# Optimization experiments

Hardware: AMD Instinct MI355X
Metric: run time of the kernel (lower is better)

Reference implementation:

```python
import math
import jax
import jax.numpy as jnp
from jax import lax

D_MODEL = 2048
BATCH = 16
SEQ = 256
DEPTH = 4
DEC_BATCH = 8
DEC_SEQ = 2048
PAST_LEN = 256

GRID_W = 64
N_MIXERS = 4
EPS = 1e-6
NEG_INF = -1e30
ROPE_BASE = 10000.0
Q_BLOCK = 128

MLA_HEADS = 16
MLA_Q_RANK = 512
MLA_KV_RANK = 512
MLA_NOPE = 128
MLA_ROPE = 64
MLA_V = 128

S5_GROUP = 16
S5_GROUPS = D_MODEL // S5_GROUP
S5_STATE = 64
S5_DT_MIN = 1e-3
S5_DT_MAX = 1e-1

HY_ORDER = 2
HY_BANDS = 8
HY_EMB = 2 * HY_BANDS + 1
HY_HIDDEN = 64
HY_DECAY_TARGET = 1e-2
HY_FAST_PCT = 0.3
HY_SLOW_PCT = 1.5
HY_MIN_DECAY = math.log(1.0 / HY_DECAY_TARGET) / HY_SLOW_PCT
HY_MAX_DECAY = math.log(1.0 / HY_DECAY_TARGET) / HY_FAST_PCT

SWA_HEADS = 16
SWA_KV_HEADS = 4
SWA_GROUP = SWA_HEADS // SWA_KV_HEADS
SWA_HEAD_DIM = D_MODEL // SWA_HEADS
SWA_WINDOW = 128
SWA_BLOCK = 128

PEER_HEADS = 8
PEER_N_KEYS = 128
PEER_EXPERTS = PEER_N_KEYS * PEER_N_KEYS
PEER_KEY_DIM = 256
PEER_TOPK = 16
PEER_CHUNK = 128

F32 = jnp.float32


def _layers_using(kind):
    return len(range(kind, DEPTH, N_MIXERS))


def _rmsnorm(x, g):
    xf = x.astype(F32)
    y = xf * lax.rsqrt(jnp.mean(xf * xf, axis=-1, keepdims=True) + EPS)
    return (y * g.astype(F32)).astype(x.dtype)


def _axial_rope_tables(n_tokens, rot_dim):
    rows = n_tokens // GRID_W
    row = jnp.repeat(jnp.arange(rows, dtype=F32), GRID_W)
    col = jnp.tile(jnp.arange(GRID_W, dtype=F32), rows)
    axis_dim = rot_dim // 2
    inv = ROPE_BASE ** (-jnp.arange(0, axis_dim, 2, dtype=F32) / axis_dim)
    ang_r = row[:, None] * inv[None, :]
    ang_c = col[:, None] * inv[None, :]
    return (jnp.cos(ang_r), jnp.sin(ang_r), jnp.cos(ang_c), jnp.sin(ang_c))


def _rotate(x, cos, sin):
    x1, x2 = jnp.split(x, 2, axis=-1)
    c = cos[None, :, None, :]
    s = sin[None, :, None, :]
    return jnp.concatenate([x1 * c - x2 * s, x1 * s + x2 * c], axis=-1)


def _apply_axial_rope(x, tables):
    cr, sr, cc, sc = tables
    xf = x.astype(F32)
    a = x.shape[-1] // 2
    out = jnp.concatenate([_rotate(xf[..., :a], cr, sr), _rotate(xf[..., a:], cc, sc)], axis=-1)
    return out.astype(x.dtype)


def _blocked_attention(q, k, v, scale, sink=None):
    B, Lq, KV, G, dk = q.shape
    nb = Lq // Q_BLOCK
    qb = jnp.moveaxis(q.reshape(B, nb, Q_BLOCK, KV, G, dk), 1, 0)

    def one_block(qblk):
        s = jnp.einsum('bqngd,bknd->bngqk', qblk, k).astype(F32) * scale
        if sink is not None:
            s_sink = jnp.broadcast_to(sink.astype(F32).reshape(1, KV, G, 1, 1), s.shape[:-1] + (1,))
            s = jnp.concatenate([s, s_sink], axis=-1)
        p = jax.nn.softmax(s, axis=-1)
        if sink is not None:
            p = p[..., :-1]
        return jnp.einsum('bngqk,bknd->bqngd', p.astype(v.dtype), v)

    out = lax.map(one_block, qb)
    return jnp.moveaxis(out, 0, 1).reshape(B, Lq, -1)


def _mla_project(h, p, tables):
    B, L, _ = h.shape
    down = h @ p['w_down']
    cq = _rmsnorm(down[..., :MLA_Q_RANK], p['g_q'])
    ckv = _rmsnorm(down[..., MLA_Q_RANK:MLA_Q_RANK + MLA_KV_RANK], p['g_kv'])
    kpe = down[..., MLA_Q_RANK + MLA_KV_RANK:][:, :, None, :]
    q = (cq @ p['w_uq']).reshape(B, L, MLA_HEADS, MLA_NOPE + MLA_ROPE)
    if tables is not None:
        q = jnp.concatenate([q[..., :MLA_NOPE], _apply_axial_rope(q[..., MLA_NOPE:], tables)], axis=-1)
        kpe = _apply_axial_rope(kpe, tables)
    return q, ckv, kpe[:, :, 0, :]


def _mla_attend(q, ckv, kpe, p):
    B, Lk, _ = ckv.shape
    kv = (ckv @ p['w_ukv']).reshape(B, Lk, MLA_HEADS, MLA_NOPE + MLA_V)
    k = jnp.concatenate([kv[..., :MLA_NOPE], jnp.broadcast_to(kpe[:, :, None, :], (B, Lk, MLA_HEADS, MLA_ROPE))], axis=-1)
    v = kv[..., MLA_NOPE:]
    o = _blocked_attention(q[:, :, :, None, :], k, v, (MLA_NOPE + MLA_ROPE) ** -0.5)
    return o @ p['w_o']


def _ssm_combine(left, right):
    a_l, b_l = left
    a_r, b_r = right
    return a_l * a_r, a_r * b_l + b_r


def _s5_mixer(h, p, init_re=None, init_im=None):
    B, L, _ = h.shape
    u = (h @ p['w_in']).astype(F32)
    u_c = u.reshape(B, L, S5_GROUPS, S5_GROUP).astype(jnp.complex64)
    y = p['d'].astype(F32) * u
    finals = []
    for d in range(2):
        lam = lax.complex(p['lam_re'][d].astype(F32), p['lam_im'][d].astype(F32))
        dt = jnp.exp(p['log_dt'][d].astype(F32))[:, None]
        a_bar = jnp.exp(lam * dt)
        b_mat = lax.complex(p['b_re'][d].astype(F32), p['b_im'][d].astype(F32))
        b_bar = ((a_bar - 1.0) / lam)[..., None] * b_mat
        c_mat = lax.complex(p['c_re'][d].astype(F32), p['c_im'][d].astype(F32))
        bu = jnp.einsum('gpc,blgc->blgp', b_bar, u_c)
        if init_re is not None:
            h0 = lax.complex(init_re[:, d].astype(F32), init_im[:, d].astype(F32))
            first = L - 1 if d == 1 else 0
            bu = bu.at[:, first].add(a_bar[None] * h0)
        a_seq = jnp.broadcast_to(a_bar, (1, L) + a_bar.shape)
        _, states = lax.associative_scan(_ssm_combine, (a_seq, bu), axis=1, reverse=(d == 1))
        y = y + jnp.real(jnp.einsum('gcp,blgp->blgc', c_mat, states)).reshape(B, L, D_MODEL)
        finals.append(states[:, 0] if d == 1 else states[:, -1])
    z = jax.nn.gelu(y).astype(h.dtype)
    out = (z * jax.nn.sigmoid(z @ p['w_gate'])) @ p['w_out']
    return out, finals


def _hyena_filter_spectra(L, p):
    t = jnp.arange(L, dtype=F32) / L
    bands = jnp.arange(1, HY_BANDS + 1, dtype=F32)
    ang = 2.0 * math.pi * t[:, None] * bands[None, :]
    feats = jnp.concatenate([t[:, None], jnp.sin(ang), jnp.cos(ang)], axis=-1)
    freq = p['f_freq'].astype(F32)
    z = jnp.sin(freq[0] * (feats @ p['f_w1'].astype(F32) + p['f_b1'].astype(F32)))
    z = jnp.sin(freq[1] * (z @ p['f_w2'].astype(F32) + p['f_b2'].astype(F32)))
    filt = (z @ p['f_w3'].astype(F32)).reshape(L, 2, HY_ORDER, D_MODEL)
    filt = filt * jnp.exp(-t[:, None, None, None] * jnp.exp(p['log_decay'].astype(F32))[None])
    fwd = filt[:, 0]
    bwd = filt[1:, 1]
    two_sided = jnp.concatenate([fwd, jnp.zeros((1, HY_ORDER, D_MODEL), F32), bwd[::-1]], axis=0)
    return jnp.fft.rfft(two_sided, axis=0)


def _fft_long_conv(u, k_f, bias):
    L = u.shape[1]
    u_f = jnp.fft.rfft(u, n=2 * L, axis=1)
    y = jnp.fft.irfft(u_f * k_f[None], n=2 * L, axis=1)[:, :L]
    return y + u * bias


def _hyena_mixer(h, p):
    z = h @ p['w_in'] + p['b_in']
    zp = jnp.pad(z, ((0, 0), (1, 1), (0, 0)))
    w = p['short_w']
    z = zp[:, :-2] * w[0] + zp[:, 1:-1] * w[1] + zp[:, 2:] * w[2] + p['short_b']
    x1, x2, v = jnp.split(z.astype(F32), 3, axis=-1)
    k_f = _hyena_filter_spectra(h.shape[1], p)
    bias = p['bias'].astype(F32)
    v = x1 * _fft_long_conv(v, k_f[:, 0], bias[0])
    v = x2 * _fft_long_conv(v, k_f[:, 1], bias[1])
    return v.astype(h.dtype) @ p['w_out']


def _swa_project(h, p, tables):
    B, L, _ = h.shape
    nq = SWA_HEADS * SWA_HEAD_DIM
    nk = SWA_KV_HEADS * SWA_HEAD_DIM
    qkv = h @ p['w_qkv']
    q = qkv[..., :nq].reshape(B, L, SWA_HEADS, SWA_HEAD_DIM)
    k = qkv[..., nq:nq + nk].reshape(B, L, SWA_KV_HEADS, SWA_HEAD_DIM)
    v = qkv[..., nq + nk:].reshape(B, L, SWA_KV_HEADS, SWA_HEAD_DIM)
    if tables is not None:
        q = _apply_axial_rope(q, tables)
        k = _apply_axial_rope(k, tables)
    return q.reshape(B, L, SWA_KV_HEADS, SWA_GROUP, SWA_HEAD_DIM), k, v


def _banded_attention(q, k, v, k_ctx, v_ctx, sink, scale):
    B, L, KV, G, d = q.shape
    nb = L // SWA_BLOCK
    qb = q.reshape(B, nb, SWA_BLOCK, KV, G, d)

    def neighbourhood(t):
        tp = jnp.pad(t, ((0, 0), (SWA_BLOCK, SWA_BLOCK), (0, 0), (0, 0))).reshape(B, nb + 2, SWA_BLOCK, KV, d)
        return jnp.concatenate([tp[:, :-2], tp[:, 1:-1], tp[:, 2:]], axis=2)

    kb = neighbourhood(k)
    vb = neighbourhood(v)
    qpos = jnp.arange(L).reshape(nb, SWA_BLOCK)
    kpos = (jnp.arange(nb)[:, None] - 1) * SWA_BLOCK + jnp.arange(3 * SWA_BLOCK)[None, :]
    valid = ((jnp.abs(qpos[:, :, None] - kpos[:, None, :]) <= SWA_WINDOW)
             & (kpos[:, None, :] >= 0) & (kpos[:, None, :] < L))
    s_loc = jnp.einsum('bnqhgd,bnkhd->bnhgqk', qb, kb).astype(F32) * scale
    s_loc = jnp.where(valid[None, :, None, None], s_loc, NEG_INF)
    s_ctx = jnp.einsum('bnqhgd,bkhd->bnhgqk', qb, k_ctx).astype(F32) * scale
    s_sink = jnp.broadcast_to(sink.astype(F32).reshape(1, 1, KV, G, 1, 1), s_loc.shape[:-1] + (1,))
    p = jax.nn.softmax(jnp.concatenate([s_loc, s_ctx, s_sink], axis=-1), axis=-1)
    n_loc = 3 * SWA_BLOCK
    n_ctx = k_ctx.shape[1]
    o = (jnp.einsum('bnhgqk,bnkhd->bnqhgd', p[..., :n_loc].astype(v.dtype), vb)
         + jnp.einsum('bnhgqk,bkhd->bnqhgd', p[..., n_loc:n_loc + n_ctx].astype(v.dtype), v_ctx))
    return o.reshape(B, L, KV * G * d)


# ... rest of the reference not shown
```

## Files before the change

### kernel.hip

```cpp
#include <hip/hip_runtime.h>
#include <cstdio>
#include <cstdint>
#define MK_PER_PHASE 0
namespace pg8 {
#define PG8_LAS __attribute__((address_space(3)))
typedef unsigned short bf16_t;
typedef short bf16x8 __attribute__((ext_vector_type(8)));
typedef float f32x4 __attribute__((ext_vector_type(4)));
typedef unsigned u32x4 __attribute__((ext_vector_type(4)));
constexpr int BM = 256, BK = 64, HALF = 128, HTB = HALF * BK * 2  , STAGE_BYTES = 8 * HTB, NXCD = 8, WGM = 8;

__host__ __device__ __forceinline__ int lds_byte(int r, int c) { const int st = (r >> 4) * 2 + (c >> 5), rr = r & 15, cc = c & 31, ob = rr * 64 + cc * 2; return st * 1024 + (ob ^ (((ob >> 9) & 1) << 5)); }
__host__ __device__ __forceinline__ void stage_rc(int b, int& R, int& C) { const int st = b / 1024, sb = b % 1024, swz = sb ^ (((sb >> 9) & 1) << 5); R = (st >> 1) * 16 + swz / 64; C = (st & 1) * 32 + (swz % 64) / 2; }
__host__ __device__ __forceinline__ int perm32(int rho) { const int n = rho >> 4, i = rho & 15; return 8 * (i >> 2) + 4 * n + (i & 3); }

struct Unit { int pm, pn, arow, half; };
struct Gemm { const bf16_t* A; const bf16_t* Bt; int M, N, K; };

struct StaticOrder {
    int nM, nN, nwg, G, c;
    __host__ __device__ void init(int M, int N, int G_, int c_) { nM = M / BM; nN = N / BM; nwg = nM * nN; G = G_; c = c_; }
    __host__ __device__ int remap(int wgid) const { const int q = nwg / NXCD, r = nwg % NXCD, xcd = wgid % NXCD, off = wgid / NXCD; return (xcd < r ? xcd * (q + 1) : r * (q + 1) + (xcd - r) * q) + off; }
    __host__ __device__ void decode(int wgid, Unit& u) const {
        const int nig = WGM * nN, gid = wgid / nig, fm = gid * WGM, gsz = (nM - fm) < WGM ? (nM - fm) : WGM;
// ... 1108 lines not shown
    if constexpr (ROLL && HY_USE_TOUCH) { if (dnext >= 0) { HY_TOUCH(tc1, ZT + (size_t)(4096 + dnext) * T + tokbase, NB * L * 2 / 128, 0); HY_TOUCH(tc1, ZT + (size_t)dnext * T + tokbase, NB * L * 2 / 128, NB * L * 2 / 128);
        HY_TOUCH(tc2, Fg + (size_t)dnext * (size_t)(2 * L), 2 * L * 2 / 128, 0); } }
    HY_CONV(XS);
    sink ^= tc1 ^ tc2;
    { const float bias1 = bias[2048 + d];
      if (fr < NB) {
#pragma unroll
        for (int i = 0; i < TPW; ++i) { const int t0 = HY_T0(i) + 4 * fq;
            const u32x2 x2 = *(const LDSP u32x2*)(VS + fr * VSROW + t0 * 2), v1 = *(const LDSP u32x2*)(XS + fr * VSROW + t0 * 2);
            u32x2 w; w.x = pk_bf16(bf_lo(x2.x) * (acc[i][0] + bias1 * bf_lo(v1.x)), bf_hi(x2.x) * (acc[i][1] + bias1 * bf_hi(v1.x)));
            w.y = pk_bf16(bf_lo(x2.y) * (acc[i][2] + bias1 * bf_lo(v1.y)), bf_hi(x2.y) * (acc[i][3] + bias1 * bf_hi(v1.y)));
            *(u32x2*)(VOT + (size_t)d * T + tokbase + fr * L + t0) = w; } } }
    __syncthreads();
#undef HY_TOUCH
#undef HY_LD
#undef HY_LDW
#undef HY_ST
#undef HY_FLD
#undef HY_FST
#undef HY_FENCE
#undef HY_PINW
#undef HY_PINF
#undef HY_CONV
#undef HY_AFRAG
#undef HY_T0
}
__device__ __forceinline__ void hy_conv_phase(LDSP unsigned char* lds, const bf16_t* ZT, const bf16_t* F, const float* short_w, const float* short_b, const float* bias, bf16_t* VOT, unsigned* sinkp) {
    unsigned sink = 0u;
    for (int u = blockIdx.x; u < 2048 + 512; u += gridDim.x) {
        if (u < 2048) hy_conv_unit<8, 2048, true, 8>(lds, u, TC, ZT, F + (size_t)2 * 2048 * 512, short_w, short_b, bias, VOT, u + (int)gridDim.x < 2048 ? u + (int)gridDim.x : -1, sink);
        else hy_conv_unit<16, 256, false, 2>(lds, 4 * (u - 2048), 0, ZT, F, short_w, short_b, bias, VOT, -1, sink);
    }
    if (sink == 0x9e3779b9u) *sinkp = sink;
}
__device__ __forceinline__ void transpose_phase(LDSP unsigned char* lds, const bf16_t* __restrict__ VOT, bf16_t* __restrict__ VO) {
    constexpr int NTB = 8, TSZ = 64 * 66;
    LDSP bf16_t* tiles = (LDSP bf16_t*)lds;
    const int tid = threadIdx.x;
    for (int t0 = blockIdx.x * NTB; t0 < 32 * 320; t0 += gridDim.x * NTB) {
        u32x4 v[NTB];
        { const int r = tid >> 3, part = tid & 7;
#pragma unroll
          for (int i = 0; i < NTB; ++i) { const int t = t0 + i, d0 = (t & 31) * 64, k0 = (t >> 5) * 64; v[i] = *(const u32x4*)(VOT + (size_t)(d0 + r) * T + k0 + part * 8); }
#pragma unroll
          for (int i = 0; i < NTB; ++i) { LDSP bf16_t* dst = tiles + i * TSZ + r * 66 + part * 8;
            dst[0] = (bf16_t)(v[i].x & 0xffff); dst[1] = (bf16_t)(v[i].x >> 16); dst[2] = (bf16_t)(v[i].y & 0xffff); dst[3] = (bf16_t)(v[i].y >> 16);
            dst[4] = (bf16_t)(v[i].z & 0xffff); dst[5] = (bf16_t)(v[i].z >> 16); dst[6] = (bf16_t)(v[i].w & 0xffff); dst[7] = (bf16_t)(v[i].w >> 16); } }
        __syncthreads();
        { const int tok = tid >> 3, part = tid & 7;
#pragma unroll
          for (int i = 0; i < NTB; ++i) { const int t = t0 + i, d0 = (t & 31) * 64, k0 = (t >> 5) * 64; unsigned e[8];
#pragma unroll
            for (int j = 0; j < 8; ++j) e[j] = tiles[i * TSZ + (part * 8 + j) * 66 + tok];
            u32x4 w; w.x = e[0] | (e[1] << 16); w.y = e[2] | (e[3] << 16); w.z = e[4] | (e[5] << 16); w.w = e[6] | (e[7] << 16);
            *(u32x4*)(VO + (size_t)(k0 + tok) * D + d0 + part * 8) = w; } }
        __syncthreads();
    }
}

__device__ __forceinline__ unsigned f2sort(float f) { const unsigned u = __float_as_uint(f); return u ^ ((u >> 31) ? 0xffffffffu : 0x80000000u); }
__device__ __forceinline__ float sort2f(unsigned s) { return __uint_as_float((s & 0x80000000u) ? (s ^ 0x80000000u) : ~s); }
__device__ __forceinline__ unsigned umax4(unsigned v) { const unsigned a = __shfl_xor(v, 16); v = v > a ? v : a; const unsigned b = __shfl_xor(v, 32); return v > b ? v : b; }

template <int N> __device__ __forceinline__ void bitonic_sort_desc(unsigned (&v)[N]) {
#pragma unroll
    for (int k = 2; k <= N; k <<= 1)
#pragma unroll
        for (int j = k >> 1; j > 0; j >>= 1)
#pragma unroll
            for (int i = 0; i < N; ++i) { const int l = i ^ j;
                if (l > i) { const unsigned x = v[i], y = v[l], mx = x > y ? x : y, mn = x > y ? y : x; if ((i & k) == 0) { v[i] = mx; v[l] = mn; } else { v[i] = mn; v[l] = mx; } } }
}
__device__ __forceinline__ void merge_top16(unsigned (&v)[16], int xr) {
    unsigned c[16];
#pragma unroll
    for (int i = 0; i < 16; ++i) { const unsigned p = (unsigned)__shfl_xor((int)v[15 - i], xr); c[i] = v[i] > p ? v[i] : p; }
#pragma unroll
    for (int j = 8; j > 0; j >>= 1)
#pragma unroll
        for (int i = 0; i < 16; ++i) { const int l = i ^ j; if (l > i) { const unsigned x = c[i], y = c[l]; c[i] = x > y ? x : y; c[l] = x > y ? y : x; } }
#pragma unroll
    for (int i = 0; i < 16; ++i) v[i] = c[i];
}
__device__ __forceinline__ void cvt_table_i4(const float* __restrict__ src, unsigned char* __restrict__ dst, float* __restrict__ scale_inv, int row_lo, int nrows);
__device__ __forceinline__ void cvt_table_fp4(const float* __restrict__ src, unsigned char* __restrict__ dst, float* __restrict__ scale_inv, int row_lo, int nrows);
__device__ __forceinline__ void peer_select_phase(LDSP unsigned char* lds, const bf16_t* __restrict__ PQ, const bf16_t* __restrict__ KEYS  , int* __restrict__ EID, float* __restrict__ GATE,
        int next_layer = -1, const float* __restrict__ cu = nullptr, const float* __restrict__ cv = nullptr, unsigned char* __restrict__ tu = nullptr, unsigned char* __restrict__ tv = nullptr, float* __restrict__ tsc = nullptr) {
    constexpr int KR = 272;
    const int tid = threadIdx.x, lane = tid & 63, wave = tid >> 6, fr = lane & 15, fq = lane >> 4;
    const int h = blockIdx.x & 7, rk = blockIdx.x >> 3, nblk = ((int)gridDim.x - h + 7) >> 3, tstride = nblk * 8;
    for (int c = tid; c < 256 * 16; c += NTH) { const int row = c >> 4, part = c & 15; *(LDSP u32x4*)(lds + row * KR + part * 16) = *(const u32x4*)(KEYS + ((size_t)(h * 2) * 128 + row) * 128 + part * 8); }
    __syncthreads();
#define PS_CONVERT() do { if (next_layer >= 0) { cvt_table_i4(cu, tu, tsc, next_layer * 16384, (next_layer + 1) * 16384); cvt_table_fp4(cv, tv, tsc + 4 * 16384, next_layer * 16384, (next_layer + 1) * 16384); } } while (0)
    LDSP int* wsc = (LDSP int*)(lds + 69632 + wave * 2048) + fr * 32;
    int tg = rk * 8 + wave;
    bf16x8 qf[2][4];
    if (tg < T / 16) {
#pragma unroll
        for (int pp = 0; pp < 2; ++pp)
#pragma unroll
            for (int ks = 0; ks < 4; ++ks) qf[pp][ks] = *(const bf16x8*)(PQ + (size_t)(tg * 16 + fr) * D + h * 256 + pp * 128 + 32 * ks + 8 * fq);
    }
    for (; tg < T / 16; tg += tstride) {
        const int tok = tg * 16 + fr;
        f32x4 acc[2][8];
#pragma unroll
        for (int pp = 0; pp < 2; ++pp) {
#pragma unroll
            for (int nt = 0; nt < 8; ++nt) acc[pp][nt] = (f32x4){0.f, 0.f, 0.f, 0.f};
#pragma unroll
            for (int ks = 0; ks < 4; ++ks)
#pragma unroll
                for (int nt = 0; nt < 8; ++nt) { const bf16x8 kf = *(const LDSP bf16x8*)(lds + (pp * 128 + 16 * nt + fr) * KR + (32 * ks + 8 * fq) * 2);
                    acc[pp][nt] = __builtin_amdgcn_mfma_f32_16x16x32_bf16(kf, qf[pp][ks], acc[pp][nt], 0, 0, 0); }
        }
        { const int tgn = tg + tstride < T / 16 ? tg + tstride : tg;
#pragma unroll
          for (int pp = 0; pp < 2; ++pp)
#pragma unroll
              for (int ks = 0; ks < 4; ++ks) qf[pp][ks] = *(const bf16x8*)(PQ + (size_t)(tgn * 16 + fr) * D + h * 256 + pp * 128 + 32 * ks + 8 * fq); }
        unsigned top[2][16];
#pragma unroll
        for (int pp = 0; pp < 2; ++pp) {
            unsigned key[32];
#pragma unroll
            for (int nt = 0; nt < 8; ++nt)
#pragma unroll
                for (int j = 0; j < 4; ++j) key[nt * 4 + j] = (f2sort(acc[pp][nt][j]) & ~127u) | (unsigned)(16 * nt + 4 * fq + j);
            bitonic_sort_desc<32>(key);
#pragma unroll
            for (int i = 0; i < 16; ++i) top[pp][i] = key[i];
            merge_top16(top[pp], 16); merge_top16(top[pp], 32);
        }
        if (fq == 0) {
#pragma unroll
            for (int i = 0; i < 16; ++i) { wsc[i] = (int)(top[0][i] & 127u); wsc[16 + i] = (int)(top[1][i] & 127u); }
        }
        float sA[4];
#pragma unroll
        for (int i = 0; i < 4; ++i) { const unsigned t0 = top[0][4 * i], t1 = top[0][4 * i + 1], t2 = top[0][4 * i + 2], t3 = top[0][4 * i + 3];
            sA[i] = sort2f((fq == 0 ? t0 : fq == 1 ? t1 : fq == 2 ? t2 : t3) & ~127u); }
        unsigned cand[16];
#pragma unroll
        for (int bb = 0; bb < 16; ++bb) cand[bb] = (f2sort(sA[0] + sort2f(top[1][bb] & ~127u)) & ~255u) | (unsigned)(fq << 4) | (unsigned)(15 - bb);
#pragma unroll
        for (int k = 0; k < 5; ++k) {
            const int i = k < 3 ? 1 : k == 3 ? 2 : 3, bb = k < 3 ? k : 0;
            unsigned x = (f2sort(sA[i] + sort2f(top[1][bb] & ~127u)) & ~255u) | (unsigned)((fq + 4 * i) << 4) | (unsigned)(15 - bb);
#pragma unroll
            for (int j = 0; j < 16; ++j) { const unsigned c0 = cand[j], mx = c0 > x ? c0 : x, mn = c0 > x ? x : c0; cand[j] = mx; x = mn; }
        }
        merge_top16(cand, 16); merge_top16(cand, 32);
        WAVE_SYNC();
        float es[16], sum = 0.f; int ids[16];
        const float v0 = sort2f(cand[0] & ~255u);
#pragma unroll
        for (int r = 0; r < 16; ++r) { const unsigned w = cand[r]; es[r] = __expf(sort2f(w & ~255u) - v0); sum += es[r];
            ids[r] = wsc[(w >> 4) & 15u] * 128 + wsc[16 + 15 - (int)(w & 15u)]; }
        const float inv = 1.f / sum;
        if (fq == 0) {
            int* ep = EID + (size_t)tok * 128 + 2 * h; float* gp = GATE + (size_t)tok * 128 + 2 * h;
#pragma unroll
            for (int r = 0; r < 16; ++r) { ep[(r & 7) * 16 + (r >> 3)] = ids[r]; gp[(r & 7) * 16 + (r >> 3)] = es[r] * inv; }
        }
        WAVE_SYNC();
    }
    PS_CONVERT();
#undef PS_CONVERT
}

#define PG_FENCE() do { asm volatile("" ::: "memory"); __builtin_amdgcn_sched_barrier(0); } while (0)
#define PE_ISSUE(buf_, tab_, ev_) do { _Pragma("unroll") for (int li_ = 0; li_ < 16; ++li_) { \
        const unsigned e_ = (unsigned)ev_[li_ >> 2][li_ & 3]; buf_[li_] = *(const u32x4*)((tab_) + (size_t)(e_ * 128u + sub16)); } } while (0)
#define PE_LOADE(ev_, n_) do { const int t_ = PE_TOK(n_); const u32x4* ep_ = (const u32x4*)(EID + (size_t)t_ * 128 + grp * 16); ev_[0] = ep_[0]; ev_[1] = ep_[1]; ev_[2] = ep_[2]; ev_[3] = ep_[3]; } while (0)
#define PE_TOK(n_) (((n_) < ntok ? t0 + (n_) * tstride : t0))

__device__ __forceinline__ void peer_u_phase(const unsigned* __restrict__ X8, const float* __restrict__ SX, const unsigned char* __restrict__ TU, const int* __restrict__ EID, bf16_t* __restrict__ PA) {
    const int lane = threadIdx.x & 63, wave = threadIdx.x >> 6, grp = lane >> 3, sub = lane & 7;
    const int vx = blockIdx.x & 7, rk = blockIdx.x >> 3, nblk = ((int)gridDim.x - vx + 7) >> 3, tstride = nblk * 8, t0 = rk * 8 + wave;
    const int ntok = t0 < T ? (T - t0 + tstride - 1) / tstride : 0, npair = (ntok + 1) >> 1;
    {
        const int s = vx;
        const unsigned char* tab = TU + (size_t)s * 16384 * 128 + 16 * sub;
        const unsigned* xb8 = X8 + 64 * s + 8 * sub;
        bf16_t* pab = PA + (size_t)s * T * 128 + grp * 16;
        u32x4 b0[16], b1[16], xa0, xb0, xa1, xb1, ev[4], evn[4];
        float sx0, sx1;
        int p_[16], xs_;
#define PU_ISSUE_Q(buf_, ev_, q_) do { _Pragma("unroll") for (int li_ = 4 * (q_); li_ < 4 * (q_) + 4; ++li_) { \
        const unsigned e_ = (unsigned)ev_[li_ >> 2][li_ & 3]; buf_[li_] = *(const u32x4*)(tab + (size_t)(e_ * 128u)); } } while (0)
#define PU_ISSUE(buf_, ev_) do { PU_ISSUE_Q(buf_, ev_, 0); PU_ISSUE_Q(buf_, ev_, 1); PU_ISSUE_Q(buf_, ev_, 2); PU_ISSUE_Q(buf_, ev_, 3); } while (0)
#define PU_LOADX(xa_, xb_, sx_, n_) do { const int t_ = PE_TOK(n_); xa_ = *(const u32x4*)(xb8 + (size_t)t_ * 512); xb_ = *(const u32x4*)(xb8 + (size_t)t_ * 512 + 4); sx_ = SX[t_]; } while (0)
#define PU_D4(w_, xlo_, xhi_, a_) do { a_ = __builtin_amdgcn_sdot4((int)((w_) & 0x0f0f0f0fu), (int)(xlo_), a_, false); a_ = __builtin_amdgcn_sdot4((int)(((w_) >> 4) & 0x0f0f0f0fu), (int)(xhi_), a_, false); } while (0)
#define PU_BEGIN(xa_, xb_) do { \
            xs_ = __builtin_amdgcn_sdot4(0x01010101, (int)xa_.x, 0, false); xs_ = __builtin_amdgcn_sdot4(0x01010101, (int)xa_.y, xs_, false); \
            xs_ = __builtin_amdgcn_sdot4(0x01010101, (int)xa_.z, xs_, false); xs_ = __builtin_amdgcn_sdot4(0x01010101, (int)xa_.w, xs_, false); \
            xs_ = __builtin_amdgcn_sdot4(0x01010101, (int)xb_.x, xs_, false); xs_ = __builtin_amdgcn_sdot4(0x01010101, (int)xb_.y, xs_, false); \
            xs_ = __builtin_amdgcn_sdot4(0x01010101, (int)xb_.z, xs_, false); xs_ = __builtin_amdgcn_sdot4(0x01010101, (int)xb_.w, xs_, false); xs_ *= -8; } while (0)
#define PU_ROWS(buf_, xa_, xb_, q_) do { _Pragma("unroll") for (int li_ = 4 * (q_); li_ < 4 * (q_) + 4; ++li_) { const u32x4 q4_ = buf_[li_]; int a_ = xs_; \
                PU_D4(q4_.x, xa_.x, xa_.y, a_); PU_D4(q4_.y, xa_.z, xa_.w, a_); PU_D4(q4_.z, xb_.x, xb_.y, a_); PU_D4(q4_.w, xb_.z, xb_.w, a_); p_[li_] = a_; } } while (0)
#define PU_END(sx_, n_) do { \
            int v8_[8], v4_[4], v2_[2]; \
            _Pragma("unroll") for (int i_ = 0; i_ < 8; ++i_) { const bool up_ = sub & 4; const int keep_ = up_ ? p_[i_ + 8] : p_[i_], send_ = up_ ? p_[i_] : p_[i_ + 8]; v8_[i_] = keep_ + dpp_i<0x141>(send_); } \
            _Pragma("unroll") for (int i_ = 0; i_ < 4; ++i_) { const bool up_ = sub & 2; const int keep_ = up_ ? v8_[i_ + 4] : v8_[i_], send_ = up_ ? v8_[i_] : v8_[i_ + 4]; v4_[i_] = keep_ + dpp_i<0x4E>(send_); } \
            _Pragma("unroll") for (int i_ = 0; i_ < 2; ++i_) { const bool up_ = sub & 1; const int keep_ = up_ ? v4_[i_ + 2] : v4_[i_], send_ = up_ ? v4_[i_] : v4_[i_ + 2]; v2_[i_] = keep_ + dpp_i<0xB1>(send_); } \
            f32x2 r_ = {(float)v2_[0] * sx_, (float)v2_[1] * sx_}; \
            if ((n_) < ntok) { const int lb_ = 2 * (sub & 1) + 4 * ((sub >> 1) & 1) + 8 * ((sub >> 2) & 1); *(unsigned*)(pab + (size_t)(t0 + (n_) * tstride) * 128 + lb_) = pk_bf16(r_.x, r_.y); } \
            asm volatile("" : "+v"(r_) :: "memory"); } while (0)
#define PU_KEEP(dst_, src_) do { dst_[0] = src_[0]; dst_[1] = src_[1]; dst_[2] = src_[2]; dst_[3] = src_[3]; } while (0)
#define PU_STEP(bc_, xac_, xbc_, sxc_, bn_, xan_, xbn_, sxn_, n_) do { \
            PU_BEGIN(xac_, xbc_); \
            PE_LOADE(evn, (n_) + 2); PU_ISSUE_Q(bn_, ev, 0); PG_FENCE(); PU_ROWS(bc_, xac_, xbc_, 0); PG_FENCE(); \
            PU_ISSUE_Q(bn_, ev, 1); PG_FENCE(); PU_ROWS(bc_, xac_, xbc_, 1); PG_FENCE(); \
            PU_ISSUE_Q(bn_, ev, 2); PG_FENCE(); PU_ROWS(bc_, xac_, xbc_, 2); PG_FENCE(); \
            PU_ISSUE_Q(bn_, ev, 3); PU_LOADX(xan_, xbn_, sxn_, (n_) + 1); PG_FENCE(); PU_ROWS(bc_, xac_, xbc_, 3); PU_END(sxc_, n_); PU_KEEP(ev, evn); PG_FENCE(); } while (0)
        if (ntok > 0) {
            PE_LOADE(ev, 0); PU_ISSUE(b0, ev); PU_LOADX(xa0, xb0, sx0, 0); PE_LOADE(ev, 1);
#pragma unroll 1
            for (int pr = 0; pr < npair; ++pr) {
                const int n = 2 * pr;
                PU_STEP(b0, xa0, xb0, sx0, b1, xa1, xb1, sx1, n);
                PU_STEP(b1, xa1, xb1, sx1, b0, xa0, xb0, sx0, n + 1);
            }
        }
#undef PU_STEP
#undef PU_KEEP
#undef PU_END
#undef PU_ROWS
#undef PU_BEGIN
#undef PU_ISSUE_Q
#undef PU_D4
#undef PU_LOADX
#undef PU_ISSUE
    }
}

__device__ __forceinline__ void peer_act_phase(const bf16_t* __restrict__ PA, const int* __restrict__ EID, const float* __restrict__ USC, const float* __restrict__ VSC, float* GATE, float* __restrict__ ISC) {
    const int n4 = T * 128 / 4, stride = gridDim.x * NTH;
    for (int i = blockIdx.x * NTH + threadIdx.x; i < n4; i += stride) {
        f32x4 acc = (f32x4){0.f, 0.f, 0.f, 0.f};
#pragma unroll
        for (int s = 0; s < 8; ++s) { const u32x2 p = *(const u32x2*)(PA + (size_t)s * T * 128 + (size_t)i * 4); acc += (f32x4){bf_lo(p.x), bf_hi(p.x), bf_lo(p.y), bf_hi(p.y)}; }
        const u32x4 e = *(const u32x4*)(EID + (size_t)i * 4); const f32x4 g = *(const f32x4*)(GATE + (size_t)i * 4);
        f32x4 w;
        w[0] = gelu_tanh(acc[0] * USC[e.x]) * g[0] * VSC[e.x]; w[1] = gelu_tanh(acc[1] * USC[e.y]) * g[1] * VSC[e.y];
        w[2] = gelu_tanh(acc[2] * USC[e.z]) * g[2] * VSC[e.z]; w[3] = gelu_tanh(acc[3] * USC[e.w]) * g[3] * VSC[e.w];
        float mx = fmaxf(fmaxf(fabsf(w[0]), fabsf(w[1])), fmaxf(fabsf(w[2]), fabsf(w[3])));
        mx = fmaxf(mx, __shfl_xor(mx, 1)); mx = fmaxf(mx, __shfl_xor(mx, 2)); mx = fmaxf(mx, __shfl_xor(mx, 4)); mx = fmaxf(mx, __shfl_xor(mx, 8)); mx = fmaxf(mx, __shfl_xor(mx, 16));
        const unsigned ex = __float_as_uint(mx) >> 23; const float sc = __uint_as_float((254u - ex) << 23);
        u32x4 o;
#pragma unroll
        for (int j = 0; j < 4; ++j) o[j] = (e[j] & 0xffffu) | ((unsigned)__builtin_bit_cast(unsigned short, (_Float16)(w[j] * sc)) << 16);
        *(u32x4*)(GATE + (size_t)i * 4) = o;
        if ((threadIdx.x & 31) == 0) ISC[i >> 5] = __uint_as_float(ex << 23);
    }
}

__device__ __forceinline__ void peer_v_phase(const unsigned char* __restrict__ TV, const int* __restrict__ EID  , const float* __restrict__ ISC, const float* __restrict__ g2  , const bf16_t* X, bf16_t* Xw) {
    const int lane = threadIdx.x & 63, wave = threadIdx.x >> 6, grp = lane >> 3, sub = lane & 7; const unsigned sub16 = 16u * sub;
    const int vx = blockIdx.x & 7, rk = blockIdx.x >> 3, nblk = ((int)gridDim.x - vx + 7) >> 3, tstride = nblk * 8, t0 = rk * 8 + wave;
    const int ntok = t0 < T ? (T - t0 + tstride - 1) / tstride : 0, npair = (ntok + 1) >> 1;
    {
        const int s = vx;
        const unsigned char* tab = TV + (size_t)s * 16384 * 128;
        const int colb = 256 * s + 32 * sub + 4 * grp;
        u32x4 b0[16], b1[16], ev[4], evn[4];
        u32x4 e0[4], e1[4]; u32x2 xo0, xo1; float is0, is1; f32x4 gg0, gg1;
#define PV_ISSUE_Q(buf_, ev_, q_) do { _Pragma("unroll") for (int li_ = 4 * (q_); li_ < 4 * (q_) + 4; ++li_) { \
            const unsigned e_ = (unsigned)ev_[li_ >> 2][li_ & 3] & 0xffffu; buf_[li_] = *(const u32x4*)(tab + (size_t)(e_ * 128u + sub16)); } } while (0)
#define PV_KEEP(keep_, ev_) do { keep_[0] = ev_[0]; keep_[1] = ev_[1]; keep_[2] = ev_[2]; keep_[3] = ev_[3]; } while (0)
#define PV_ISSUE(buf_, keep_, ev_) do { PV_ISSUE_Q(buf_, ev_, 0); PV_ISSUE_Q(buf_, ev_, 1); PV_ISSUE_Q(buf_, ev_, 2); PV_ISSUE_Q(buf_, ev_, 3); PV_KEEP(keep_, ev_); } while (0)
#define PV_LOADX(xo_, is_, gg_, n_) do { const int t_ = PE_TOK(n_); xo_ = *(const u32x2*)(X + (size_t)t_ * D + colb); is_ = ISC[t_]; gg_ = *(const f32x4*)(g2 + (size_t)cond_of(t_) * 4 * 12288 + colb); } while (0)
#define PV_CVT(w_, s_) __builtin_bit_cast(h2_t, __builtin_amdgcn_cvt_scalef32_pk_f16_fp4((w_), 1.0f, s_))
#define PV_DW(w_, o0_, o1_, o2_, o3_) do { o0_ = __builtin_elementwise_fma(PV_CVT(w_, 0), w2_, o0_); o1_ = __builtin_elementwise_fma(PV_CVT(w_, 1), w2_, o1_); \
            o2_ = __builtin_elementwise_fma(PV_CVT(w_, 2), w2_, o2_); o3_ = __builtin_elementwise_fma(PV_CVT(w_, 3), w2_, o3_); } while (0)
        h2_t o_[16];
#define PV_BEGIN() do { _Pragma("unroll") for (int j_ = 0; j_ < 16; ++j_) o_[j_] = (h2_t){(_Float16)0.f, (_Float16)0.f}; } while (0)
#define PV_ROWS(buf_, wv_, q_) do { _Pragma("unroll") for (int li_ = 4 * (q_); li_ < 4 * (q_) + 4; ++li_) { const u32x4 q4_ = buf_[li_]; unsigned ww_ = wv_[li_ >> 2][li_ & 3]; asm volatile("" : "+v"(ww_));   \
                const _Float16 wk_ = __builtin_bit_cast(h2_t, ww_).y; const h2_t w2_ = {wk_, wk_}; \
                PV_DW(q4_.x, o_[0], o_[1], o_[2], o_[3]); PV_DW(q4_.y, o_[4], o_[5], o_[6], o_[7]); PV_DW(q4_.z, o_[8], o_[9], o_[10], o_[11]); PV_DW(q4_.w, o_[12], o_[13], o_[14], o_[15]); } } while (0)
#define PV_END(xo_, isc_, gg_, n_) do { \
            h2_t v8_[8], v4_[4], v2_[2]; \
            _Pragma("unroll") for (int i_ = 0; i_ < 8; ++i_) v8_[i_] = xsum32h(o_[i_], o_[i_ + 8]); \
            _Pragma("unroll") for (int i_ = 0; i_ < 4; ++i_) v4_[i_] = xsum16h(v8_[i_], v8_[i_ + 4]); \
            _Pragma("unroll") for (int i_ = 0; i_ < 2; ++i_) { const bool up_ = grp & 1; const h2_t keep_ = up_ ? v4_[i_ + 2] : v4_[i_], send_ = up_ ? v4_[i_] : v4_[i_ + 2]; \
                v2_[i_] = keep_ + __builtin_bit_cast(h2_t, dpp_i<0x128>(__builtin_bit_cast(int, send_))); } \
            f32x4 r_ = {(float)v2_[0].x, (float)v2_[0].y, (float)v2_[1].x, (float)v2_[1].y}; r_ = r_ * isc_; \
            if ((n_) < ntok) { const int t_ = t0 + (n_) * tstride; const f32x4 g_ = gg_; \
                const f32x4 xf_ = {bf_lo(xo_.x), bf_hi(xo_.x), bf_lo(xo_.y), bf_hi(xo_.y)}; const f32x4 y_ = xf_ + g_ * r_; u32x2 yo_; yo_.x = pk_bf16(y_[0], y_[1]); yo_.y = pk_bf16(y_[2], y_[3]); *(u32x2*)(Xw + (size_t)t_ * D + colb) = yo_; } \
            asm volatile("" : "+v"(r_) :: "memory"); } while (0)
#define PV_STEP(bc_, ec_, xoc_, isc_, ggc_, bn_, en_, xon_, isn_, ggn_, n_) do { \
            PV_BEGIN(); \
            PE_LOADE(evn, (n_) + 2); PV_ISSUE_Q(bn_, ev, 0); PG_FENCE(); PV_ROWS(bc_, ec_, 0); PG_FENCE(); \
            PV_ISSUE_Q(bn_, ev, 1); PG_FENCE(); PV_ROWS(bc_, ec_, 1); PG_FENCE(); \
            PV_ISSUE_Q(bn_, ev, 2); PG_FENCE(); PV_ROWS(bc_, ec_, 2); PG_FENCE(); \
            PV_ISSUE_Q(bn_, ev, 3); PV_KEEP(en_, ev); PV_LOADX(xon_, isn_, ggn_, (n_) + 1); PG_FENCE(); PV_ROWS(bc_, ec_, 3); PV_END(xoc_, isc_, ggc_, n_); PV_KEEP(ev, evn); PG_FENCE(); } while (0)
        if (ntok > 0) {
            PE_LOADE(ev, 0); PV_ISSUE(b0, e0, ev); PV_LOADX(xo0, is0, gg0, 0); PE_LOADE(ev, 1);
#pragma unroll 1
            for (int pr = 0; pr < npair; ++pr) {
                const int n = 2 * pr;
                PV_STEP(b0, e0, xo0, is0, gg0, b1, e1, xo1, is1, gg1, n);
                PV_STEP(b1, e1, xo1, is1, gg1, b0, e0, xo0, is0, gg0, n + 1);
            }
        }
#undef PV_STEP
#undef PV_END
#undef PV_ROWS
#undef PV_BEGIN
#undef PV_KEEP
#undef PV_ISSUE_Q
#undef PV_DW
#undef PV_CVT
#undef PV_LOADX
#undef PV_ISSUE
    }
}
#undef PE_TOK
#undef PE_LOADE
#undef PE_ISSUE


__device__ __forceinline__ void cvt_table_i4(const float* __restrict__ src, unsigned char* __restrict__ dst, float* __restrict__ scale_inv, int row_lo, int nrows  ) {
    const int lane = threadIdx.x & 63, gw = row_lo + blockIdx.x * 8 + (threadIdx.x >> 6), nw = gridDim.x * 8;
    f32x4 vn[8];
    if (gw < nrows) {
#pragma unroll
        for (int q = 0; q < 8; ++q) vn[q] = __builtin_nontemporal_load((const f32x4*)(src + (size_t)gw * 2048 + 256 * q + 4 * lane)); }
    for (int row = gw; row < nrows; row += nw) {
        f32x4 v[8]; float mx = 0.f, ss = 0.f;
#pragma unroll
        for (int q = 0; q < 8; ++q) v[q] = vn[q];
        { const int rn = row + nw < nrows ? row + nw : row;
#pragma unroll
          for (int q = 0; q < 8; ++q) vn[q] = __builtin_nontemporal_load((const f32x4*)(src + (size_t)rn * 2048 + 256 * q + 4 * lane)); }
        asm volatile("" ::: "memory"); __builtin_amdgcn_sched_barrier(0);
#pragma unroll
        for (int q = 0; q < 8; ++q) { mx = fmaxf(mx, fmaxf(fmaxf(fabsf(v[q][0]), fabsf(v[q][1])), fmaxf(fabsf(v[q][2]), fabsf(v[q][3])))); ss += v[q][0] * v[q][0] + v[q][1] * v[q][1] + v[q][2] * v[q][2] + v[q][3] * v[q][3]; }
        mx = fmaxf(mx, __shfl_xor(mx, 32)); mx = fmaxf(mx, __shfl_xor(mx, 16)); mx = fmaxf(mx, __shfl_xor(mx, 8)); mx = fmaxf(mx, __shfl_xor(mx, 4)); mx = fmaxf(mx, __shfl_xor(mx, 2)); mx = fmaxf(mx, __shfl_xor(mx, 1));
        ss = wave_sum(ss);
        float step = fminf(0.36f * sqrtf(ss * (1.f / 2048.f)), mx * (1.f / 7.f)); if (!(step > 0.f)) step = 1.f;
        const float sc = 1.f / step;
        const int layer = row >> 14, e = row & 16383;
#pragma unroll
        for (int q = 0; q < 8; ++q) {
            unsigned nib = 0u;
#pragma unroll
            for (int j = 0; j < 4; ++j) { int qi = (int)rintf(v[q][j] * sc); qi = qi < -7 ? -7 : qi > 7 ? 7 : qi; nib |= (unsigned)(qi + 8) << (8 * j); }
            const unsigned other = (unsigned)__shfl_xor((int)nib, 1);
            if ((lane & 1) == 0) *(unsigned*)(dst + (((size_t)layer * 8 + q) * 16384 + e) * 128 + 4 * (lane >> 1)) = nib | (other << 4); }
        if (lane == 0) scale_inv[row] = step;
    }
}

__device__ __forceinline__ void cvt_table_fp4(const float* __restrict__ src, unsigned char* __restrict__ dst, float* __restrict__ scale_inv, int row_lo, int nrows  ) {
    const int lane = threadIdx.x & 63, gw = row_lo + blockIdx.x * 8 + (threadIdx.x >> 6), nw = gridDim.x * 8;
    f32x4 vn[8];
    if (gw < nrows) {
#pragma unroll
        for (int q = 0; q < 8; ++q) vn[q] = __builtin_nontemporal_load((const f32x4*)(src + (size_t)gw * 2048 + 256 * q + 4 * lane)); }
    for (int row = gw; row < nrows; row += nw) {
        f32x4 v[8]; float mx = 0.f, ss = 0.f;
#pragma unroll
        for (int q = 0; q < 8; ++q) v[q] = vn[q];
        { const int rn = row + nw < nrows ? row + nw : row;
#pragma unroll
          for (int q = 0; q < 8; ++q) vn[q] = __builtin_nontemporal_load((const f32x4*)(src + (size_t)rn * 2048 + 256 * q + 4 * lane)); }
        asm volatile("" ::: "memory"); __builtin_amdgcn_sched_barrier(0);
#pragma unroll
        for (int q = 0; q < 8; ++q) { mx = fmaxf(mx, fmaxf(fmaxf(fabsf(v[q][0]), fabsf(v[q][1])), fmaxf(fabsf(v[q][2]), fabsf(v[q][3])))); ss += v[q][0] * v[q][0] + v[q][1] * v[q][1] + v[q][2] * v[q][2] + v[q][3] * v[q][3]; }
        mx = fmaxf(mx, __shfl_xor(mx, 32)); mx = fmaxf(mx, __shfl_xor(mx, 16)); mx = fmaxf(mx, __shfl_xor(mx, 8)); mx = fmaxf(mx, __shfl_xor(mx, 4)); mx = fmaxf(mx, __shfl_xor(mx, 2)); mx = fmaxf(mx, __shfl_xor(mx, 1));
        ss = wave_sum(ss);
        float unit = fminf(0.48f * sqrtf(ss * (1.f / 2048.f)), mx * (1.f / 6.f)); if (!(unit > 0.f)) unit = 1.f;
        const float sc = 1.f / unit;
        const int layer = row >> 14, e = row & 16383;
#pragma unroll
        for (int q = 0; q < 8; ++q) {
            const float c0 = fminf(fmaxf(v[q][0] * sc, -6.f), 6.f), c1 = fminf(fmaxf(v[q][1] * sc, -6.f), 6.f), c2 = fminf(fmaxf(v[q][2] * sc, -6.f), 6.f), c3 = fminf(fmaxf(v[q][3] * sc, -6.f), 6.f);
            unsigned p = 0u;
            p = __builtin_amdgcn_cvt_scalef32_pk_fp4_f32(p, c0, c1, 1.0f, 0); p = __builtin_amdgcn_cvt_scalef32_pk_fp4_f32(p, c2, c3, 1.0f, 1);
            const unsigned other = (unsigned)__shfl_xor((int)p, 1);
            if ((lane & 1) == 0) *(unsigned*)(dst + (((size_t)layer * 8 + q) * 16384 + e) * 128 + 4 * (lane >> 1)) = (p & 0xffffu) | (other << 16); }
        if (lane == 0) scale_inv[row] = unit;
    }
}

#ifndef MK_PER_PHASE
#define MK_PER_PHASE 0
#endif
constexpr int N_PHASES = 47;
#ifndef DUP
#define DUP 0
#endif
struct Args { const float* in[N_IN]; float* out; unsigned char* ws; int lo, hi; };
static_assert(sizeof(Args) == (N_IN + 2) * 8 + 8, "Args has padding");

template <int LAYER>
__device__ __forceinline__ void peer_phases(int sub, LDSP unsigned char* lds, const Args& a, float* mod) {
    unsigned char* ws = a.ws; unsigned char* scr = ws + WS_SCR;
    bf16_t* X = (bf16_t*)(ws + WS_X); bf16_t* H = (bf16_t*)(ws + WS_H);
    const unsigned char* TU = ws + WS_UT + (size_t)LAYER * 16384 * (D / 2); const unsigned char* TV = ws + WS_VTAB + (size_t)LAYER * 16384 * (D / 2);
    const float* USC = (const float*)(ws + WS_TSC) + LAYER * 16384; const float* VSC = (const float*)(ws + WS_TSC) + (4 + LAYER) * 16384;
    int* EID = (int*)(ws + WS_EID); float* GATE = (float*)(ws + WS_GATE); bf16_t* PA = (bf16_t*)(scr + SC_PA);
    if (sub == 0) norm_phase<true>(nullptr, nullptr, X, a.in[I_N2G] + LAYER * D, mod + LAYER * 12288 + 6144, nullptr, (unsigned*)(scr + SC_X8), (float*)(scr + SC_SX));
    else if (sub == 1) run_gemm_i8_tok(lds, scr + SC_X8, ws + WS_PEERQ + (size_t)LAYER * D * D, 2048,
                                    FStoreBf16Scaled{(bf16_t*)(scr + SC_PQ), D, (const float*)(scr + SC_SX), (const float*)(ws + WS_PEERQ + 4 * (size_t)2048 * 2048) + LAYER * 2048});
    else if (sub == 2) peer_select_phase(lds, (const bf16_t*)(scr + SC_PQ), (const bf16_t*)(ws + WS_PKEYS) + (size_t)LAYER * 16 * 128 * 128, EID, GATE,
                                            LAYER < 3 ? LAYER + 1 : -1, a.in[I_PU], a.in[I_PV], ws + WS_UT, ws + WS_VTAB, (float*)(ws + WS_TSC));
    else if (sub == 3) { if (DUP & 1) peer_u_phase((const unsigned*)(scr + SC_X8), (const float*)(scr + SC_SX), TU, EID, PA); peer_u_phase((const unsigned*)(scr + SC_X8), (const float*)(scr + SC_SX), TU, EID, PA); }
    else if (sub == 4) peer_act_phase(PA, EID, USC, VSC, GATE, (float*)(scr + SC_ISC));
    else { if (DUP & 1) peer_v_phase(TV, (const int*)GATE, (const float*)(scr + SC_ISC), mod + LAYER * 12288 + 10240, X, (bf16_t*)(scr + 300 * MB)); peer_v_phase(TV, (const int*)GATE, (const float*)(scr + SC_ISC), mod + LAYER * 12288 + 10240, X, X); }
}

template <int PH>
__global__ void __launch_bounds__(NTH, 2) mk_fwd(Args a) {
    extern __shared__ __attribute__((aligned(16))) unsigned char lds_raw[];
    LDSP unsigned char* lds = (LDSP unsigned char*)lds_raw;
    unsigned char* ws = a.ws; unsigned char* scr = ws + WS_SCR;
    float* mod = (float*)(ws + WS_MOD); float* rope = (float*)(ws + WS_ROPE);
    bf16_t* X = (bf16_t*)(ws + WS_X); bf16_t* H = (bf16_t*)(ws + WS_H);
    const float* xp = a.in[I_XP]; const float* xs = a.in[I_XS];
    volatile LAS unsigned* xbw = (volatile LAS unsigned*)(lds + LDS_BYTES - 16);
    if (threadIdx.x == 0) { xbw[0] = 0u; xbw[1] = 0u; xbw[2] = 0u; xbw[3] = 0u; }
    __syncthreads();
    XcdBarrier bar; bar.bar = (unsigned*)(ws + WS_CTL); bar.x = 0; bar.st = xbw;
    if (!MK_PER_PHASE) bar = xcd_barrier_post((unsigned*)(ws + WS_CTL), xbw);
    const int lo = a.lo, hi = a.hi;
#ifndef ONLY
#define ONLY -1
#endif
#ifndef STOP_AFTER
#define STOP_AFTER 46
#endif
#define IN(k) ((PH < 0 || PH == (k)) && (ONLY < 0 || ONLY == (k)) && ((k) <= STOP_AFTER || (k) == 46) && lo <= (k) && (k) < hi)
#ifndef SEAMX
#define SEAMX 1
#endif
#define SEAM(k) do { if (!MK_PER_PHASE && IN((k) + 1)) { xcd_barrier(bar); if (SEAMX > 1) xcd_barrier(bar); } } while (0)

    if (IN(0)) {
#ifndef P0REP
#define P0REP 0
#endif
#define P0R(i) for (int rep_ = 0; rep_ < (((P0REP) >> (i)) & 1 ? 2 : 1); ++rep_)
        P0R(0) mod_phase(lds, a.in[I_CCTX], a.in[I_C], a.in[I_MODW], a.in[I_MODB], mod);
        rope_tables(rope);
        P0R(1) hy_filter_phase(lds, a.in[I_HFW1], a.in[I_HFB1], a.in[I_HFFREQ], a.in[I_HFW2], a.in[I_HFB2], a.in[I_HFW3], a.in[I_HLD], (bf16_t*)(ws + WS_HYF));
        P0R(2) cvt_transpose_all((LDSP float*)lds, a.in, ws);
        P0R(3) cvt_transpose_i8(lds, a.in[I_PWQ], ws + WS_PEERQ, (float*)(ws + WS_PEERQ + 4 * (size_t)2048 * 2048), 4);
        cvt_direct(a.in[I_PKEYS], (bf16_t*)(ws + WS_PKEYS), (size_t)4 * 16 * 128 * 128);
        P0R(4) { cvt_table_i4(a.in[I_PU], ws + WS_UT, (float*)(ws + WS_TSC), 0, 16384);
                 cvt_table_fp4(a.in[I_PV], ws + WS_VTAB, (float*)(ws + WS_TSC) + 4 * 16384, 0, 16384); }
        SEAM(0);
    }
    if (IN(1)) { norm_phase<false>(xp, xs, nullptr, a.in[I_N1G], mod, H); SEAM(1); }
    if (IN(2)) { run_gemm(lds, H, (const bf16_t*)(ws + WS_WDOWN), T, 1280, D, FStoreBf16{(bf16_t*)(scr + SC_DOWN), 1280}); SEAM(2); }
    if (IN(3)) { mla_rows_phase((const bf16_t*)(scr + SC_DOWN), a.in[I_MGQ], a.in[I_MGKV], a.in[I_CCKV], a.in[I_CKPE], rope, (bf16_t*)(scr + SC_CQ), (bf16_t*)(scr + SC_CKV), (bf16_t*)(scr + SC_KPE),
                                a.out + OUT_CKV, a.out + OUT_KPE); SEAM(3); }
    if (IN(4)) {
        run_gemm(lds, (const bf16_t*)(scr + SC_CQ), (const bf16_t*)(ws + WS_WUQ), T, 3072, 512, FMlaQ{(bf16_t*)(scr + SC_MQ), rope});
        run_gemm(lds, (const bf16_t*)(scr + SC_CKV), (const bf16_t*)(ws + WS_WUK), NKEY, 2048, 512, FStoreBf16{(bf16_t*)(scr + SC_KN), 2048});
        run_gemm(lds, (const bf16_t*)(ws + WS_WUV), (const bf16_t*)(scr + SC_CKV), 2048, NKEY, 512, FStoreBf16{(bf16_t*)(scr + SC_MVT), NKEY});
        SEAM(4); }
    if (IN(5)) { if (DUP & 4) attn_phase<0>(lds, (const bf16_t*)(scr + SC_MQ), (const bf16_t*)(scr + SC_KN), (const bf16_t*)(scr + SC_KPE), (const bf16_t*)(scr + SC_MVT), (bf16_t*)(scr + SC_MO), nullptr);
        attn_phase<0>(lds, (const bf16_t*)(scr + SC_MQ), (const bf16_t*)(scr + SC_KN), (const bf16_t*)(scr + SC_KPE), (const bf16_t*)(scr + SC_MVT), (bf16_t*)(scr + SC_MO), nullptr); SEAM(5); }
    if (IN(6)) { run_gemm_tok(lds, (const bf16_t*)(scr + SC_MO), (const bf16_t*)(ws + WS_WOMLA), D, FResidIn{xp, xs, X, mod + 0 * 12288 + 4096}); SEAM(6); }
// ... 102 lines not shown
```

Measured before the change: 6.978 ms.

## Interleave next-layer PEER table quantization into the expert-select loop

The quantization of the next layer's U/V expert tables to int4/fp4 used to run after the PEER top-k selection loop. It is now split into per-row steps, and each step is issued inside the selection loop: the row is loaded, then converted one step later, so the global loads overlap with the sort and merge compute. Any rows left over are drained after the loop. The cost is extra register pressure from holding a row buffer across the selection loop, which could reduce occupancy or cause spills in an already heavy function.

```diff
diff --git a/kernel.hip b/kernel.hip
--- a/kernel.hip
+++ b/kernel.hip
@@ -1214,8 +1214,8 @@
 #pragma unroll
     for (int i = 0; i < 16; ++i) v[i] = c[i];
 }
-__device__ __forceinline__ void cvt_table_i4(const float* __restrict__ src, unsigned char* __restrict__ dst, float* __restrict__ scale_inv, int row_lo, int nrows);
-__device__ __forceinline__ void cvt_table_fp4(const float* __restrict__ src, unsigned char* __restrict__ dst, float* __restrict__ scale_inv, int row_lo, int nrows);
+__device__ __forceinline__ void cvt_row_i4(const f32x4 (&v)[8], int row, unsigned char* __restrict__ dst, float* __restrict__ scale_inv, int lane);
+__device__ __forceinline__ void cvt_row_fp4(const f32x4 (&v)[8], int row, unsigned char* __restrict__ dst, float* __restrict__ scale_inv, int lane);
 __device__ __forceinline__ void peer_select_phase(LDSP unsigned char* lds, const bf16_t* __restrict__ PQ, const bf16_t* __restrict__ KEYS  , int* __restrict__ EID, float* __restrict__ GATE,
         int next_layer = -1, const float* __restrict__ cu = nullptr, const float* __restrict__ cv = nullptr, unsigned char* __restrict__ tu = nullptr, unsigned char* __restrict__ tv = nullptr, float* __restrict__ tsc = nullptr) {
     constexpr int KR = 272;
@@ -1223,7 +1223,15 @@
     const int h = blockIdx.x & 7, rk = blockIdx.x >> 3, nblk = ((int)gridDim.x - h + 7) >> 3, tstride = nblk * 8;
     for (int c = tid; c < 256 * 16; c += NTH) { const int row = c >> 4, part = c & 15; *(LDSP u32x4*)(lds + row * KR + part * 16) = *(const u32x4*)(KEYS + ((size_t)(h * 2) * 128 + row) * 128 + part * 8); }
     __syncthreads();
-#define PS_CONVERT() do { if (next_layer >= 0) { cvt_table_i4(cu, tu, tsc, next_layer * 16384, (next_layer + 1) * 16384); cvt_table_fp4(cv, tv, tsc + 4 * 16384, next_layer * 16384, (next_layer + 1) * 16384); } } while (0)
+    f32x4 cr[8]; int cj = 0;
+    const int cgw = __builtin_amdgcn_readfirstlane((int)blockIdx.x * 8 + wave), cnw = (int)gridDim.x * 8, cper = (16384 + cnw - 1) / cnw, cnit = next_layer >= 0 ? 2 * cper : 0;
+#define CV_OK(j_) ((j_) < cnit && cgw + ((j_) % cper) * cnw < 16384)
+#define CV_ROW(j_) (next_layer * 16384 + cgw + ((j_) % cper) * cnw)
+#define CV_ISSUE(j_) do { if (CV_OK(j_)) { const float* sp_ = ((j_) / cper ? cv : cu) + (size_t)CV_ROW(j_) * 2048 + 4 * lane; \
+        _Pragma("unroll") for (int q_ = 0; q_ < 8; ++q_) cr[q_] = __builtin_nontemporal_load((const f32x4*)(sp_ + 256 * q_)); } } while (0)
+#define CV_FINISH(j_) do { if (CV_OK(j_)) { if ((j_) / cper) cvt_row_fp4(cr, CV_ROW(j_), tv, tsc + 4 * 16384, lane); else cvt_row_i4(cr, CV_ROW(j_), tu, tsc, lane); } } while (0)
+#define CV_STEP() do { CV_FINISH(cj); ++cj; CV_ISSUE(cj); } while (0)
+    CV_ISSUE(0);
     LDSP int* wsc = (LDSP int*)(lds + 69632 + wave * 2048) + fr * 32;
     int tg = rk * 8 + wave;
     bf16x8 qf[2][4];
@@ -1263,6 +1271,7 @@
 #pragma unroll
             for (int i = 0; i < 16; ++i) top[pp][i] = key[i];
             merge_top16(top[pp], 16); merge_top16(top[pp], 32);
+            CV_STEP();
         }
         if (fq == 0) {
 #pragma unroll
@@ -1295,10 +1304,15 @@
 #pragma unroll
             for (int r = 0; r < 16; ++r) { ep[(r & 7) * 16 + (r >> 3)] = ids[r]; gp[(r & 7) * 16 + (r >> 3)] = es[r] * inv; }
         }
+        CV_STEP();
         WAVE_SYNC();
     }
-    PS_CONVERT();
-#undef PS_CONVERT
+    while (cj < cnit) CV_STEP();
+#undef CV_STEP
+#undef CV_FINISH
+#undef CV_ISSUE
+#undef CV_ROW
+#undef CV_OK
 }
 
 #define PG_FENCE() do { asm volatile("" ::: "memory"); __builtin_amdgcn_sched_barrier(0); } while (0)
@@ -1453,20 +1467,8 @@
 #undef PE_ISSUE
 
 
-__device__ __forceinline__ void cvt_table_i4(const float* __restrict__ src, unsigned char* __restrict__ dst, float* __restrict__ scale_inv, int row_lo, int nrows  ) {
-    const int lane = threadIdx.x & 63, gw = row_lo + blockIdx.x * 8 + (threadIdx.x >> 6), nw = gridDim.x * 8;
-    f32x4 vn[8];
-    if (gw < nrows) {
-#pragma unroll
-        for (int q = 0; q < 8; ++q) vn[q] = __builtin_nontemporal_load((const f32x4*)(src + (size_t)gw * 2048 + 256 * q + 4 * lane)); }
-    for (int row = gw; row < nrows; row += nw) {
-        f32x4 v[8]; float mx = 0.f, ss = 0.f;
-#pragma unroll
-        for (int q = 0; q < 8; ++q) v[q] = vn[q];
-        { const int rn = row + nw < nrows ? row + nw : row;
-#pragma unroll
-          for (int q = 0; q < 8; ++q) vn[q] = __builtin_nontemporal_load((const f32x4*)(src + (size_t)rn * 2048 + 256 * q + 4 * lane)); }
-        asm volatile("" ::: "memory"); __builtin_amdgcn_sched_barrier(0);
+__device__ __forceinline__ void cvt_row_i4(const f32x4 (&v)[8], int row, unsigned char* __restrict__ dst, float* __restrict__ scale_inv, int lane) {
+        float mx = 0.f, ss = 0.f;
 #pragma unroll
         for (int q = 0; q < 8; ++q) { mx = fmaxf(mx, fmaxf(fmaxf(fabsf(v[q][0]), fabsf(v[q][1])), fmaxf(fabsf(v[q][2]), fabsf(v[q][3])))); ss += v[q][0] * v[q][0] + v[q][1] * v[q][1] + v[q][2] * v[q][2] + v[q][3] * v[q][3]; }
         mx = fmaxf(mx, __shfl_xor(mx, 32)); mx = fmaxf(mx, __shfl_xor(mx, 16)); mx = fmaxf(mx, __shfl_xor(mx, 8)); mx = fmaxf(mx, __shfl_xor(mx, 4)); mx = fmaxf(mx, __shfl_xor(mx, 2)); mx = fmaxf(mx, __shfl_xor(mx, 1));
@@ -1482,23 +1484,27 @@
             const unsigned other = (unsigned)__shfl_xor((int)nib, 1);
             if ((lane & 1) == 0) *(unsigned*)(dst + (((size_t)layer * 8 + q) * 16384 + e) * 128 + 4 * (lane >> 1)) = nib | (other << 4); }
         if (lane == 0) scale_inv[row] = step;
-    }
-}
-
-__device__ __forceinline__ void cvt_table_fp4(const float* __restrict__ src, unsigned char* __restrict__ dst, float* __restrict__ scale_inv, int row_lo, int nrows  ) {
+}
+__device__ __forceinline__ void cvt_table_i4(const float* __restrict__ src, unsigned char* __restrict__ dst, float* __restrict__ scale_inv, int row_lo, int nrows  ) {
     const int lane = threadIdx.x & 63, gw = row_lo + blockIdx.x * 8 + (threadIdx.x >> 6), nw = gridDim.x * 8;
     f32x4 vn[8];
     if (gw < nrows) {
 #pragma unroll
         for (int q = 0; q < 8; ++q) vn[q] = __builtin_nontemporal_load((const f32x4*)(src + (size_t)gw * 2048 + 256 * q + 4 * lane)); }
     for (int row = gw; row < nrows; row += nw) {
-        f32x4 v[8]; float mx = 0.f, ss = 0.f;
+        f32x4 v[8];
 #pragma unroll
         for (int q = 0; q < 8; ++q) v[q] = vn[q];
         { const int rn = row + nw < nrows ? row + nw : row;
 #pragma unroll
           for (int q = 0; q < 8; ++q) vn[q] = __builtin_nontemporal_load((const f32x4*)(src + (size_t)rn * 2048 + 256 * q + 4 * lane)); }
         asm volatile("" ::: "memory"); __builtin_amdgcn_sched_barrier(0);
+        cvt_row_i4(v, row, dst, scale_inv, lane);
+    }
+}
+
+__device__ __forceinline__ void cvt_row_fp4(const f32x4 (&v)[8], int row, unsigned char* __restrict__ dst, float* __restrict__ scale_inv, int lane) {
+        float mx = 0.f, ss = 0.f;
 #pragma unroll
         for (int q = 0; q < 8; ++q) { mx = fmaxf(mx, fmaxf(fmaxf(fabsf(v[q][0]), fabsf(v[q][1])), fmaxf(fabsf(v[q][2]), fabsf(v[q][3])))); ss += v[q][0] * v[q][0] + v[q][1] * v[q][1] + v[q][2] * v[q][2] + v[q][3] * v[q][3]; }
         mx = fmaxf(mx, __shfl_xor(mx, 32)); mx = fmaxf(mx, __shfl_xor(mx, 16)); mx = fmaxf(mx, __shfl_xor(mx, 8)); mx = fmaxf(mx, __shfl_xor(mx, 4)); mx = fmaxf(mx, __shfl_xor(mx, 2)); mx = fmaxf(mx, __shfl_xor(mx, 1));
@@ -1514,6 +1520,22 @@
             const unsigned other = (unsigned)__shfl_xor((int)p, 1);
             if ((lane & 1) == 0) *(unsigned*)(dst + (((size_t)layer * 8 + q) * 16384 + e) * 128 + 4 * (lane >> 1)) = (p & 0xffffu) | (other << 16); }
         if (lane == 0) scale_inv[row] = unit;
+}
+__device__ __forceinline__ void cvt_table_fp4(const float* __restrict__ src, unsigned char* __restrict__ dst, float* __restrict__ scale_inv, int row_lo, int nrows  ) {
+    const int lane = threadIdx.x & 63, gw = row_lo + blockIdx.x * 8 + (threadIdx.x >> 6), nw = gridDim.x * 8;
+    f32x4 vn[8];
+    if (gw < nrows) {
+#pragma unroll
+        for (int q = 0; q < 8; ++q) vn[q] = __builtin_nontemporal_load((const f32x4*)(src + (size_t)gw * 2048 + 256 * q + 4 * lane)); }
+    for (int row = gw; row < nrows; row += nw) {
+        f32x4 v[8];
+#pragma unroll
+        for (int q = 0; q < 8; ++q) v[q] = vn[q];
+        { const int rn = row + nw < nrows ? row + nw : row;
+#pragma unroll
+          for (int q = 0; q < 8; ++q) vn[q] = __builtin_nontemporal_load((const f32x4*)(src + (size_t)rn * 2048 + 256 * q + 4 * lane)); }
+        asm volatile("" ::: "memory"); __builtin_amdgcn_sched_barrier(0);
+        cvt_row_fp4(v, row, dst, scale_inv, lane);
     }
 }
 
```

Measured after the change: 6.910 ms. Within noise of the previous version (-1.0%).
